# Kernel optimization log

Hardware: AMD Instinct MI355X
Metric: run time of the kernel (lower is better)

## Reference

```python
import math, functools
import jax, jax.numpy as jnp
from jax import lax
import numpy as np

D_MODEL = 1024
BATCH = 8
SEQ = 2048
DEPTH = 2

GRID_W = 64
CTX_LEN = 256
HEAD_DIM = 64
ROPE_THETA = 10000.0
ROPE_FREQS = HEAD_DIM // 4
Q_BLOCK = 128
A_HEADS = 8
A_KV_HEADS = 2
B_HEADS = 4
B_V_DIM = 2 * HEAD_DIM
C_HEADS = 8
C_KV_HEADS = 2
C_WINDOW = 128
D_HEADS = 8
NA_ROWS = 8
NA_COLS = 16
EVEN_SPLITS = (A_HEADS * HEAD_DIM, A_KV_HEADS * HEAD_DIM, A_KV_HEADS * HEAD_DIM,
               2 * B_HEADS * HEAD_DIM, 2 * B_HEADS * HEAD_DIM, B_HEADS * B_V_DIM)
ODD_SPLITS = (C_HEADS * HEAD_DIM, C_KV_HEADS * HEAD_DIM, C_KV_HEADS * HEAD_DIM,
              D_HEADS * HEAD_DIM, D_HEADS * HEAD_DIM, D_HEADS * HEAD_DIM)
IN_WIDTH = sum(EVEN_SPLITS)
MIX_WIDTH = A_HEADS * HEAD_DIM + B_HEADS * B_V_DIM
D_FF = 4 * D_MODEL
N_EVEN = (DEPTH + 1) // 2
N_ODD = DEPTH // 2
EPS = 1e-6
NEG = -1e30


def split_cols(p, sizes):
    return jnp.split(p, np.cumsum(sizes)[:-1].tolist(), axis=-1)


def rms_norm(x, g):
    xf = x.astype(jnp.float32)
    y = xf * lax.rsqrt(jnp.mean(jnp.square(xf), axis=-1, keepdims=True) + EPS)
    return (y * g.astype(jnp.float32)).astype(x.dtype)


def modulate(h, shift, scale):
    return h * (1 + scale) + shift


def lambda_init(layer):
    return 0.8 - 0.6 * math.exp(-0.3 * layer)


def axial_rope_tables(T, dtype):
    t = jnp.arange(T, dtype=jnp.int32)
    pos = jnp.stack([t // GRID_W, t % GRID_W], axis=-1).astype(jnp.float32)
    inv = ROPE_THETA ** (-jnp.arange(ROPE_FREQS, dtype=jnp.float32) / ROPE_FREQS)
    ang = pos[..., None] * inv
    return jnp.cos(ang).astype(dtype), jnp.sin(ang).astype(dtype)


def apply_axial_rope(x, cos, sin):
    xs = x.reshape(x.shape[:-1] + (2, 2, ROPE_FREQS))
    x1, x2 = xs[..., 0, :], xs[..., 1, :]
    c, s = cos[:, None], sin[:, None]
    return jnp.stack([x1 * c - x2 * s, x2 * c + x1 * s], axis=-2).reshape(x.shape)


def map_query_blocks(fn, *qs):
    B, T = qs[0].shape[:2]
    nb = T // Q_BLOCK
    blocks = tuple(jnp.moveaxis(a.reshape((B, nb, Q_BLOCK) + a.shape[2:]), 1, 0) for a in qs)
    out = lax.map(lambda args: fn(*args), blocks)
    return jnp.moveaxis(out, 0, 1).reshape((B, T) + out.shape[3:])


def gqa_attend(q, k, v):
    s = jnp.einsum('bqkgd,bskd->bkgqs', q, k).astype(jnp.float32)
    p = jax.nn.softmax(s, axis=-1).astype(v.dtype)
    return jnp.einsum('bkgqs,bskd->bqkgd', p, v)


def diff_attend(q, k, v, lam):
    s = jnp.einsum('bqhjd,bshjd->bhjqs', q, k).astype(jnp.float32)
    p = jax.nn.softmax(s, axis=-1)
    a = (p[:, :, 0] - lam * p[:, :, 1]).astype(v.dtype)
    return jnp.einsum('bhqs,bshe->bqhe', a, v)


def sink_attend(q, k, v, sink):
    s = jnp.einsum('bqkgd,bskd->bkgqs', q, k).astype(jnp.float32)
    sk = jnp.broadcast_to(sink.astype(jnp.float32)[None, :, :, None, None], s.shape[:-1] + (1,))
    p = jax.nn.softmax(jnp.concatenate([sk, s], axis=-1), axis=-1)[..., 1:].astype(v.dtype)
    return jnp.einsum('bkgqs,bskd->bqkgd', p, v)


def windowed_attend(q, k, v, k_ctx, v_ctx, sink):
    B, T = q.shape[:2]
    L = k_ctx.shape[1]
    nb = T // C_WINDOW

    def band(a):
        ap = jnp.pad(a, ((0, 0), (C_WINDOW, C_WINDOW), (0, 0), (0, 0)))
        ap = ap.reshape((B, nb + 2, C_WINDOW) + a.shape[2:])
        return jnp.concatenate([ap[:, :-2], ap[:, 1:-1], ap[:, 2:]], axis=2)

    kb, vb = band(k), band(v)
    qb = q.reshape((B, nb, C_WINDOW) + q.shape[2:])
    i = jnp.arange(C_WINDOW)[:, None]
    j = jnp.arange(3 * C_WINDOW)[None, :]
    kpos = jnp.arange(nb)[:, None, None] * C_WINDOW - C_WINDOW + j
    valid = (jnp.abs(j - C_WINDOW - i) <= C_WINDOW)[None] & (kpos >= 0) & (kpos < T)
    s_loc = jnp.einsum('bnqkgd,bnskd->bnkgqs', qb, kb).astype(jnp.float32)
    s_loc = jnp.where(valid[None, :, None, None], s_loc, NEG)
    s_ctx = jnp.einsum('bnqkgd,bskd->bnkgqs', qb, k_ctx).astype(jnp.float32)
    sk = jnp.broadcast_to(sink.astype(jnp.float32)[None, None, :, :, None, None], s_ctx.shape[:-1] + (1,))
    p = jax.nn.softmax(jnp.concatenate([sk, s_ctx, s_loc], axis=-1), axis=-1)
    p_ctx = p[..., 1:1 + L].astype(v.dtype)
    p_loc = p[..., 1 + L:].astype(v.dtype)
    o = (jnp.einsum('bnkgqs,bskd->bnqkgd', p_ctx, v_ctx)
         + jnp.einsum('bnkgqs,bnskd->bnqkgd', p_loc, vb))
    return o.reshape(q.shape)


def neighborhood_attend(q, k, v, k_ctx, v_ctx, rpb):
    B, T, H, Dh = q.shape
    rows = T // GRID_W
    kh = min(NA_ROWS, rows)
    kw = NA_COLS
    L = k_ctx.shape[1]
    r = jnp.arange(rows)
    rs = jnp.clip(r - kh // 2, 0, rows - kh)
    row_idx = rs[:, None] + jnp.arange(kh)[None, :]

    def gather_rows(a):
        return a.reshape(B, rows, GRID_W, H, Dh)[:, row_idx].reshape(B, rows, kh * GRID_W, H, Dh)

    kg, vg = gather_rows(k), gather_rows(v)
    qg = q.reshape(B, rows, GRID_W, H, Dh)
    cq = jnp.arange(GRID_W)
    cs = jnp.clip(cq - kw // 2, 0, GRID_W - kw)
    ck = jnp.tile(jnp.arange(GRID_W), kh)
    col_valid = (ck[None] >= cs[:, None]) & (ck[None] < cs[:, None] + kw)
    dr = jnp.repeat(row_idx - r[:, None], GRID_W, axis=1)
    dc = jnp.clip(ck[None] - cq[:, None], -(kw - 1), kw - 1)
    bias = rpb[:, dr[:, None, :] + NA_ROWS - 1, dc[None] + NA_COLS - 1]
    bias = jnp.moveaxis(bias, 0, 1).astype(jnp.float32)
    s_loc = jnp.einsum('brqhd,brshd->brhqs', qg, kg).astype(jnp.float32) + bias
    s_loc = jnp.where(col_valid, s_loc, NEG)
    s_ctx = jnp.einsum('brqhd,bshd->brhqs', qg, k_ctx).astype(jnp.float32)
    p = jax.nn.softmax(jnp.concatenate([s_ctx, s_loc], axis=-1), axis=-1)
    p_ctx = p[..., :L].astype(v.dtype)
    p_loc = p[..., L:].astype(v.dtype)
    o = (jnp.einsum('brhqs,bshd->brqhd', p_ctx, v_ctx)
         + jnp.einsum('brhqs,brshd->brqhd', p_loc, vg))
    return o.reshape(B, T, H * Dh)


def even_mixer(h_x, h_c, w_in, w_out, qk_g, lam_p, subln_g, lam0, cos, sin, with_ctx):
    scale = HEAD_DIM ** -0.5
    g_a = A_HEADS // A_KV_HEADS

    def project(h, rope):
        n, s = h.shape[:2]
        qa, ka, va, qb, kb, vb = split_cols(h @ w_in, EVEN_SPLITS)
        qa = rms_norm(qa.reshape(n, s, A_HEADS, HEAD_DIM), qk_g[0])
        ka = rms_norm(ka.reshape(n, s, A_KV_HEADS, HEAD_DIM), qk_g[1])
        qb = qb.reshape(n, s, 2 * B_HEADS, HEAD_DIM)
        kb = kb.reshape(n, s, 2 * B_HEADS, HEAD_DIM)
        if rope:
            qa, ka = apply_axial_rope(qa, cos, sin), apply_axial_rope(ka, cos, sin)
            qb, kb = apply_axial_rope(qb, cos, sin), apply_axial_rope(kb, cos, sin)
        return ((qa * scale).reshape(n, s, A_KV_HEADS, g_a, HEAD_DIM), ka,
                va.reshape(n, s, A_KV_HEADS, HEAD_DIM),
                (qb * scale).reshape(n, s, B_HEADS, 2, HEAD_DIM),
                kb.reshape(n, s, B_HEADS, 2, HEAD_DIM),
                vb.reshape(n, s, B_HEADS, B_V_DIM))

    lam = (jnp.exp(jnp.sum(lam_p[0] * lam_p[1]).astype(jnp.float32))
           - jnp.exp(jnp.sum(lam_p[2] * lam_p[3]).astype(jnp.float32)) + lam0)
    qa_x, ka_x, va_x, qb_x, kb_x, vb_x = project(h_x, True)
    qa_c, ka_c, va_c, qb_c, kb_c, vb_c = project(h_c, False)
    ka_all = jnp.concatenate([ka_c, ka_x], axis=1)
    va_all = jnp.concatenate([va_c, va_x], axis=1)
    kb_all = jnp.concatenate([kb_c, kb_x], axis=1)
    vb_all = jnp.concatenate([vb_c, vb_x], axis=1)
    B, T = h_x.shape[:2]
    o_a = map_query_blocks(lambda q: gqa_attend(q, ka_all, va_all), qa_x).reshape(B, T, -1)
    o_b = map_query_blocks(lambda q: diff_attend(q, kb_all, vb_all, lam), qb_x)
    o_b = (rms_norm(o_b, subln_g) * (1 - lam0)).reshape(B, T, -1)
    out_x = jnp.concatenate([o_a, o_b], axis=-1) @ w_out
    out_c = None
    if with_ctx:
        n, L = h_c.shape[:2]
        oa_c = gqa_attend(qa_c, ka_c, va_c).reshape(n, L, -1)
        ob_c = (rms_norm(diff_attend(qb_c, kb_c, vb_c, lam), subln_g) * (1 - lam0)).reshape(n, L, -1)
        out_c = jnp.concatenate([oa_c, ob_c], axis=-1) @ w_out
    return out_x, out_c


def odd_mixer(h_x, h_c, w_in, w_out, sink, rpb, cos, sin, with_ctx):
    scale = HEAD_DIM ** -0.5
    g_c = C_HEADS // C_KV_HEADS
    sink = sink.reshape(C_KV_HEADS, g_c)

    def project(h, rope):
        n, s = h.shape[:2]
        qc, kc, vc, qd, kd, vd = split_cols(h @ w_in, ODD_SPLITS)
        qc = qc.reshape(n, s, C_HEADS, HEAD_DIM)
        kc = kc.reshape(n, s, C_KV_HEADS, HEAD_DIM)
        if rope:
            qc, kc = apply_axial_rope(qc, cos, sin), apply_axial_rope(kc, cos, sin)
        return ((qc * scale).reshape(n, s, C_KV_HEADS, g_c, HEAD_DIM), kc,
                vc.reshape(n, s, C_KV_HEADS, HEAD_DIM),
                qd.reshape(n, s, D_HEADS, HEAD_DIM) * scale,
                kd.reshape(n, s, D_HEADS, HEAD_DIM),
                vd.reshape(n, s, D_HEADS, HEAD_DIM))

    qc_x, kc_x, vc_x, qd_x, kd_x, vd_x = project(h_x, True)
    qc_c, kc_c, vc_c, qd_c, kd_c, vd_c = project(h_c, False)
    B, T = h_x.shape[:2]
    o_c = windowed_attend(qc_x, kc_x, vc_x, kc_c, vc_c, sink).reshape(B, T, -1)
    o_d = neighborhood_attend(qd_x, kd_x, vd_x, kd_c, vd_c, rpb)
    out_x = jnp.concatenate([o_c, o_d], axis=-1) @ w_out
    out_c = None
    if with_ctx:
        n, L = h_c.shape[:2]
        oc_c = sink_attend(qc_c, kc_c, vc_c, sink).reshape(n, L, -1)
        od_c = gqa_attend(qd_c[:, :, :, None], kd_c, vd_c).reshape(n, L, -1)
        out_c = jnp.concatenate([oc_c, od_c], axis=-1) @ w_out
    return out_x, out_c


def squared_relu_mlp(h, w1, w2):
    return jnp.square(jax.nn.relu(h @ w1)) @ w2


def setup_inputs(seed: int = 0) -> dict:
    key = jax.random.key(seed)
    ks = jax.random.split(key, 16)
    f32 = jnp.float32

    def nrm(k, shape, s):
        return jax.random.normal(k, shape, f32) * s

    return {
        "x": nrm(ks[0], (BATCH, SEQ, D_MODEL), 1.0),
        "c": nrm(ks[1], (BATCH, D_MODEL), 1.0),
        "ctx": nrm(ks[2], (BATCH, CTX_LEN, D_MODEL), 1.0),
        "c_ctx": nrm(ks[3], (D_MODEL,), 1.0),
        "w_mod": nrm(ks[4], (DEPTH, D_MODEL, 6 * D_MODEL), D_MODEL ** -0.5),
        "b_mod": nrm(ks[5], (DEPTH, 6 * D_MODEL), 0.02),
# ... rest of the reference not shown
```

## Files before the change

### kernel.hip

```cpp
#include <hip/hip_runtime.h>
#include <hip/hip_cooperative_groups.h>
#include <cstdint>
#include <cstdio>
namespace cg = cooperative_groups;

#ifndef MULTI
#define MULTI 0
#endif

#define DI __device__ __forceinline__
typedef unsigned short bf16_t;
typedef short bf16x8 __attribute__((ext_vector_type(8)));
typedef short s16x4 __attribute__((ext_vector_type(4)));
typedef float f32x2 __attribute__((ext_vector_type(2)));
typedef float f32x4 __attribute__((ext_vector_type(4)));
typedef float f32x16 __attribute__((ext_vector_type(16)));
typedef unsigned u32x2 __attribute__((ext_vector_type(2)));
typedef unsigned u32x4 __attribute__((ext_vector_type(4)));
typedef __bf16 bf16x2_t __attribute__((ext_vector_type(2)));

constexpr int NB = 8, T = 2048, LC = 256, P = 2304, R = NB * P, DM = 1024, INW = 2304, FF = 4096;
constexpr int NTHR = 512, NWV = 8;
constexpr int LDS_BYTES = 131072;
constexpr float EPS = 1e-6f;
// ... 1 lines not shown

constexpr size_t OFF_BAR = 0;
constexpr size_t OFF_MOD = 16384;
constexpr size_t OFF_ROPE = OFF_MOD + 2 * 9 * 6144 * 4;
constexpr size_t OFF_W1 = 524288;
constexpr size_t OFF_W2 = OFF_W1 + (size_t)FF * DM * 2;
constexpr size_t OFF_X = OFF_W2 + (size_t)FF * DM * 2;
constexpr size_t OFF_A = OFF_X + (size_t)R * DM * 4;
constexpr size_t OFF_WIN = OFF_A + (size_t)R * DM * 2;
constexpr size_t OFF_WOUT = OFF_WIN + (size_t)INW * DM * 2;
constexpr size_t OFF_B = OFF_WOUT + (size_t)DM * DM * 2;
constexpr size_t OFF_Q = OFF_B;
constexpr size_t OFF_K = OFF_Q + (size_t)R * DM * 2;
constexpr size_t OFF_VT = OFF_K + (size_t)R * 640 * 2;
constexpr size_t OFF_U = OFF_WIN;
constexpr size_t WS_END = OFF_U + (size_t)16384 * FF * 2;
static_assert(OFF_VT + (size_t)R * 640 * 2 <= WS_END && WS_END <= 268435456ull, "workspace map");

struct Params {
  const float *x, *c, *ctx, *c_ctx, *w_mod, *b_mod, *norm_g, *w_in, *w_out, *w_mlp_in, *w_mlp_out, *qk_norm_a, *diff_lambda, *diff_subln, *sink_c, *rpb_d;
  float* out;
  unsigned char* ws;
};

struct Ctx { int tid, bid, nb; };
DI unsigned pk2(float lo, float hi) { f32x2 v = {lo, hi}; return __builtin_bit_cast(unsigned, __builtin_convertvector(v, bf16x2_t)); }
DI float bflo(unsigned u) { return __uint_as_float(u << 16); }
DI float bfhi(unsigned u) { return __uint_as_float(u & 0xffff0000u); }
DI int clampi(int v, int lo, int hi) { return v < lo ? lo : (v > hi ? hi : v); }
DI int crow(int i, int hh) { return (i & 3) + 8 * (i >> 2) + 4 * hh; }

// ... 48 lines not shown
      XB_SPIN(xb_ld(&bar[XB_XGEN(b.x)]) == gen, bar);
      __builtin_amdgcn_fence(__ATOMIC_ACQUIRE, "agent");
      asm volatile("s_waitcnt vmcnt(0)" ::: "memory");
    }
  }
  __syncthreads();
}

namespace pg8 {
#define PG8_LAS __attribute__((address_space(3)))
constexpr int BM = 256, BK = 64, HALF = 128, HTB = HALF * BK * 2  , STAGE_BYTES = 8 * HTB, NXCD = 8, WGM = 8;
__host__ __device__ __forceinline__ int lds_byte(int r, int c) { const int st = (r >> 4) * 2 + (c >> 5), rr = r & 15, cc = c & 31, ob = rr * 64 + cc * 2; return st * 1024 + (ob ^ (((ob >> 9) & 1) << 5)); }
__host__ __device__ __forceinline__ void stage_rc(int b, int& R, int& C) { const int st = b / 1024, sb = b % 1024, swz = sb ^ (((sb >> 9) & 1) << 5); R = (st >> 1) * 16 + swz / 64; C = (st & 1) * 32 + (swz % 64) / 2; }
__host__ __device__ __forceinline__ int perm32(int rho) { const int n = rho >> 4, i = rho & 15; return 8 * (i >> 2) + 4 * n + (i & 3); }

struct Unit { int pm, pn, pa; };
struct Gemm { const bf16_t* A; const bf16_t* Bt; int M, N, K; };

struct StaticOrder {
    int nM, nN, nwg, G, c, map, a_local, c_local;
    __device__ void init(int nMt, int nNt, int G_, int c_, int map_, int a_local_, int c_local_) { nM = nMt; nN = nNt; nwg = nM * nN; G = G_; c = c_; map = map_; a_local = a_local_; c_local = c_local_; }
    __device__ bool next(int i, Unit& u) const {
        const long L = (long)i * G + c; if (L >= nwg) return false;
        int wgid = (int)L; { const int q = nwg / NXCD, r = nwg % NXCD, xcd = wgid % NXCD, off = wgid / NXCD; wgid = (xcd < r ? xcd * (q + 1) : r * (q + 1) + (xcd - r) * q) + off; }
        const int nig = WGM * nN, gid = wgid / nig, fm = gid * WGM, gsz = (nM - fm) < WGM ? (nM - fm) : WGM;
        const int mi = fm + ((wgid % nig) % gsz); u.pn = (wgid % nig) / gsz;
        const int gt = map == 0 ? mi : (map == 1 ? ((mi >> 3) * 9 + 1 + (mi & 7)) : mi * 9);
        u.pa = a_local ? mi : gt; u.pm = c_local ? mi : gt; return true;
    }
    __device__ __forceinline__ void a_ready(const Unit&) const {}
    __device__ __forceinline__ void done(const Unit&) const {}
};

template <int ACT  > struct EpiBf16 {
    static constexpr bool PERM = true, AFTER_DRAIN = false;
    bf16_t* O; int ldc;
    __device__ __forceinline__ void operator()(const f32x4 (&acc)[2][2][4][2], const Unit& u, int wr, int wc, int fr, int fq) const {
        const int row0 = u.pm * BM + wr * 64 + fr; const int col0 = u.pn * BM + wc * 32 + 8 * fq;
#pragma unroll
        for (int ai = 0; ai < 2; ++ai)
#pragma unroll
            for (int m = 0; m < 4; ++m) { bf16_t* rowp = O + (size_t)(row0 + ai * HALF + m * 16) * ldc + col0;
#pragma unroll
                for (int bj = 0; bj < 2; ++bj) { f32x4 v0 = acc[ai][bj][m][0], v1 = acc[ai][bj][m][1];
                    if (ACT == 2) {
#pragma unroll
                        for (int j = 0; j < 4; ++j) { const float a = v0[j] > 0.f ? v0[j] : 0.f, b = v1[j] > 0.f ? v1[j] : 0.f; v0[j] = a * a; v1[j] = b * b; } }
                    u32x4 w; w.x = pk2(v0[0], v0[1]); w.y = pk2(v0[2], v0[3]); w.z = pk2(v1[0], v1[1]); w.w = pk2(v1[2], v1[3]);
                    *(u32x4*)(rowp + bj * HALF) = w; } }
    }
};
struct EpiInproj {
    static constexpr bool PERM = false, AFTER_DRAIN = false;
    const float* qk_g; const float* rt; bf16_t* Qb; bf16_t* Kb; bf16_t* Vt; int layer;
    __device__ __forceinline__ void operator()(const f32x4 (&acc)[2][2][4][2], const Unit& u, int wr, int wc, int fr, int fq) const {
        asm volatile("" : "+v"(fr), "+v"(fq));
        const int hc = 4 * u.pn + wc;
// ... 45 lines not shown
                bf16_t* d = Vt + ((size_t)(b * 10 + cidx) * 64 + fq * 4) * P + pp;
#pragma unroll
                for (int nt = 0; nt < 4; ++nt) {
                    const unsigned u0 = pk2(v[nt][0], v[nt][1]), u1 = pk2(v[nt][2], v[nt][3]);
                    bf16_t* dd = d + (size_t)(nt * 16) * P;
                    dd[0] = (bf16_t)(u0 & 0xffffu); dd[P] = (bf16_t)(u0 >> 16); dd[2 * P] = (bf16_t)(u1 & 0xffffu); dd[3 * P] = (bf16_t)(u1 >> 16);
                }
            }
            asm volatile("" ::: "memory");
        }
    }
};
template <class Epi, class Sched, bool ALIGN_EPI = false, bool SP2 = false>
__device__ __forceinline__ void gemm_phase(PG8_LAS unsigned char* lds, const Gemm g, const Sched& S, const Epi& E, const int tid) {
    const int wid = __builtin_amdgcn_readfirstlane(tid >> 6), lane = tid & 63, wr = wid >> 2, wc = wid & 3, fr = lane & 15, fq = lane >> 4;
    const int K = g.K, nt = K / BK;
    unsigned voffA[2], voffB[2];
#pragma unroll
    for (int i = 0; i < 2; ++i) { int R, C; stage_rc(tid * 16 + i * 8192, R, C); const int Rb = Epi::PERM ? ((R & ~31) + perm32(R & 31)) : R;
        voffA[i] = (unsigned)(R * K + C) * 2u; voffB[i] = (unsigned)(Rb * K + C) * 2u; }
    const size_t kstep = (size_t)(BK * 2);
    const size_t hstep = (size_t)HALF * K * 2;
    const size_t tstep = 2 * hstep;
    const unsigned ldsw = (unsigned)wid * 1024u;
    const int aoff = lds_byte(wr * 64 + fr, fq * 8), boff = lds_byte(wc * 32 + fr, fq * 8);
#define PG8_SA(b, h) (((b) * 2 + (h)) * HTB)
#define PG8_SB(b, h) ((4 + (b) * 2 + (h)) * HTB)
#define PG8_STAGE(bufoff, gbase, voff) do { _Pragma("unroll") for (int _i = 0; _i < 2; ++_i) \
        __builtin_amdgcn_global_load_lds((const unsigned*)((const char*)(gbase) + (voff)[_i]), (PG8_LAS unsigned*)(lds + (bufoff) + ldsw + _i * 8192), 16, 0, 0); } while (0)
#define PG8_LDA(dst, b, h) do { _Pragma("unroll") for (int m = 0; m < 4; ++m) _Pragma("unroll") for (int k = 0; k < 2; ++k) dst[m][k] = *(const PG8_LAS bf16x8*)(lds + PG8_SA(b, h) + aoff + m * 2048 + k * 1024); } while (0)
#define PG8_LDB(dst, b, h) do { _Pragma("unroll") for (int n = 0; n < 2; ++n) _Pragma("unroll") for (int k = 0; k < 2; ++k) dst[n][k] = *(const PG8_LAS bf16x8*)(lds + PG8_SB(b, h) + boff + n * 2048 + k * 1024); } while (0)
// ... 3 lines not shown
#define PG8_WAIT_L(n) asm volatile("s_waitcnt lgkmcnt(" #n ")" ::: "memory")
#define PG8_BAR __builtin_amdgcn_s_barrier()
#define PG8_SCHED __builtin_amdgcn_sched_barrier(0)
    Unit cur, nxt; int ui = 0;
    if (!S.next(0, cur)) return;
    f32x4 acc[2][2][4][2];
#pragma unroll
    for (int a = 0; a < 2; ++a)
#pragma unroll
        for (int b = 0; b < 2; ++b)
#pragma unroll
            for (int m = 0; m < 4; ++m)
#pragma unroll
                for (int n = 0; n < 2; ++n) acc[a][b][m][n] = (f32x4){0.f, 0.f, 0.f, 0.f};
    bf16x8 At[4][2], B0[2][2], B1[2][2];
    const char* cA = (const char*)g.A + (size_t)cur.pa * tstep; const char* cB = (const char*)g.Bt + (size_t)cur.pn * tstep;
    S.a_ready(cur);
    if constexpr (SP2) {
        PG8_STAGE(PG8_SB(0, 0), cB, voffB); PG8_STAGE(PG8_SB(0, 1), cB + hstep, voffB); PG8_STAGE(PG8_SA(0, 0), cA, voffA); PG8_STAGE(PG8_SA(0, 1), cA + hstep, voffA);
        if (wr == 1) PG8_BAR;
        PG8_WAIT_V(2); PG8_BAR;
        PG8_STAGE(PG8_SB(1, 0), cB + kstep, voffB); PG8_STAGE(PG8_SA(1, 0), cA + kstep, voffA); PG8_STAGE(PG8_SB(1, 1), cB + hstep + kstep, voffB);
        PG8_WAIT_V(6); PG8_BAR;
    } else {
        PG8_STAGE(PG8_SB(0, 0), cB, voffB); PG8_STAGE(PG8_SA(0, 0), cA, voffA); PG8_STAGE(PG8_SB(0, 1), cB + hstep, voffB); PG8_STAGE(PG8_SA(0, 1), cA + hstep, voffA);
        if (wr == 1) PG8_BAR;
        PG8_WAIT_V(4); PG8_BAR;
        PG8_STAGE(PG8_SB(1, 0), cB + kstep, voffB); PG8_STAGE(PG8_SA(1, 0), cA + kstep, voffA); PG8_STAGE(PG8_SB(1, 1), cB + hstep + kstep, voffB);
        PG8_WAIT_V(6); PG8_BAR;
    }
    for (;;) {
        const bool has_next = S.next(ui + 1, nxt);
        const char* nA = has_next ? (const char*)g.A + (size_t)nxt.pa * tstep : cA; const char* nB = has_next ? (const char*)g.Bt + (size_t)nxt.pn * tstep : cB;
        for (int t = 0; t < nt; t += 2) {
            const bool last = (t == nt - 2);
            const char* a1 = cA + (size_t)(t + 1) * kstep;
            const char* a2 = last ? nA : cA + (size_t)(t + 2) * kstep; const char* b2 = last ? nB : cB + (size_t)(t + 2) * kstep;
            const char* a3 = a2 + kstep; const char* b3 = b2 + kstep;
            if (last && has_next) S.a_ready(nxt);
            if constexpr (SP2) {
            PG8_LDB(B0, 0, 0); PG8_LDB(B1, 0, 1); PG8_SCHED; PG8_LDA(At, 0, 0); PG8_STAGE(PG8_SA(1, 1), a1 + hstep, voffA);
            PG8_WAIT_V(8); PG8_WAIT_L(0); PG8_BAR; PG8_MMA(0, 0, At, B0); PG8_MMA(0, 1, At, B1); PG8_BAR; PG8_SCHED;
            PG8_LDA(At, 0, 1); PG8_STAGE(PG8_SB(0, 0), b2, voffB); PG8_STAGE(PG8_SB(0, 1), b2 + hstep, voffB); PG8_STAGE(PG8_SA(0, 0), a2, voffA);
            PG8_WAIT_V(8); PG8_WAIT_L(0); PG8_BAR; PG8_MMA(1, 0, At, B0); PG8_MMA(1, 1, At, B1); PG8_BAR; PG8_SCHED;
            PG8_LDB(B0, 1, 0); PG8_LDB(B1, 1, 1); PG8_SCHED; PG8_LDA(At, 1, 0); PG8_STAGE(PG8_SA(0, 1), a2 + hstep, voffA);
            PG8_WAIT_V(8); PG8_WAIT_L(0); PG8_BAR; PG8_MMA(0, 0, At, B0); PG8_MMA(0, 1, At, B1); PG8_BAR; PG8_SCHED;
            PG8_LDA(At, 1, 1); PG8_STAGE(PG8_SB(1, 0), b3, voffB); PG8_STAGE(PG8_SB(1, 1), b3 + hstep, voffB); PG8_STAGE(PG8_SA(1, 0), a3, voffA);
            PG8_WAIT_V(8); PG8_WAIT_L(0); PG8_BAR; PG8_MMA(1, 0, At, B0); PG8_MMA(1, 1, At, B1); PG8_BAR; PG8_SCHED;
// ... 119 lines not shown
  for (int it = cx.bid * NWV + w; it < nrows; it += cx.nb * NWV) {
    const int row = latent_only ? ((it >> 11) * P + LC + (it & 2047)) : it;
    const int b = row / P, pp = row - b * P, mi = (pp < LC) ? 8 : b;
    const float* modp = mod + (size_t)(layer * 9 + mi) * 6144;
    const float* resid;
    if (mode == 0 || (mode == 1 && layer == 0)) resid = (pp < LC) ? p.ctx + ((size_t)b * LC + pp) * DM : p.x + ((size_t)b * T + pp - LC) * DM;
    else resid = X + (size_t)row * DM;
    f32x4 xv[4];
#pragma unroll
    for (int i = 0; i < 4; ++i) xv[i] = *(const f32x4*)(resid + lane * 4 + 256 * i);
    if (mode != 0) {
      const bf16_t* src = (mode == 1 ? MF : HA) + (size_t)row * DM;
      const float* gate = modp + (mode == 1 ? 2048 : 5120);
      const float* na = p.norm_g + (size_t)(layer * 4 + (mode == 1 ? 1 : 3)) * DM;
      f32x4 mv[4]; float ss = 0.f;
#pragma unroll
      for (int i = 0; i < 4; ++i) { const u32x2 u = *(const u32x2*)(src + lane * 4 + 256 * i); mv[i] = (f32x4){bflo(u.x), bfhi(u.x), bflo(u.y), bfhi(u.y)};
        ss += mv[i][0] * mv[i][0] + mv[i][1] * mv[i][1] + mv[i][2] * mv[i][2] + mv[i][3] * mv[i][3]; }
      ss = wave_sum(ss);
      const float rstd = rsqrtf(ss * (1.f / DM) + EPS);
#pragma unroll
      for (int i = 0; i < 4; ++i) { const f32x4 g = *(const f32x4*)(gate + lane * 4 + 256 * i), n = *(const f32x4*)(na + lane * 4 + 256 * i);
        xv[i] = xv[i] + g * (mv[i] * rstd * n); }
      float* dst = (mode == 2 && layer == 1) ? p.out + ((size_t)b * T + pp - LC) * DM : X + (size_t)row * DM;
#pragma unroll
      for (int i = 0; i < 4; ++i) *(f32x4*)(dst + lane * 4 + 256 * i) = xv[i];
    }
    if (!(mode == 2 && layer == 1)) {
      const float* nb; const float* sh; const float* sc;
      if (mode == 0) { nb = p.norm_g + (size_t)(layer * 4 + 0) * DM; sh = modp; sc = modp + 1024; }
      else if (mode == 1) { nb = p.norm_g + (size_t)(layer * 4 + 2) * DM; sh = modp + 3072; sc = modp + 4096; }
      else { const float* modn = mod + (size_t)((layer + 1) * 9 + mi) * 6144; nb = p.norm_g + (size_t)((layer + 1) * 4 + 0) * DM; sh = modn; sc = modn + 1024; }
      float ss = 0.f;
#pragma unroll
      for (int i = 0; i < 4; ++i) ss += xv[i][0] * xv[i][0] + xv[i][1] * xv[i][1] + xv[i][2] * xv[i][2] + xv[i][3] * xv[i][3];
      ss = wave_sum(ss);
      const float rstd = rsqrtf(ss * (1.f / DM) + EPS);
      bf16_t* hd = HA + (size_t)row * DM;
#pragma unroll
      for (int i = 0; i < 4; ++i) { const f32x4 n = *(const f32x4*)(nb + lane * 4 + 256 * i), s1 = *(const f32x4*)(sc + lane * 4 + 256 * i), s0 = *(const f32x4*)(sh + lane * 4 + 256 * i);
        const f32x4 hv = (xv[i] * rstd * n) * (1.f + s1) + s0;
        *(u32x2*)(hd + lane * 4 + 256 * i) = (u32x2){pk2(hv[0], hv[1]), pk2(hv[2], hv[3])}; }
    }
  }
}

constexpr int VS_OFF = 16384, RPB_OFF = 16384 + 128 * 136;
template <int MODE>
DI void attn_item(const Ctx& cx, const Params& p, unsigned char* lds, int b, int h, int q0, int n0, int t1s, int t1e) {
  constexpr int NDB = (MODE == 1) ? 4 : 2;
  constexpr int NK = (MODE == 1) ? 2 : 1;
  constexpr int NVC = NDB / 2;
  const int t = cx.tid, lane = t & 63, w = t >> 6, r32 = lane & 31, hh = lane >> 5;
  const bf16_t* Qb = (const bf16_t*)(p.ws + OFF_Q); const bf16_t* Kb = (const bf16_t*)(p.ws + OFF_K); const bf16_t* Vt = (const bf16_t*)(p.ws + OFF_VT);
  bf16_t* Ob = (bf16_t*)(p.ws + OFF_A);
  int cq, ck, cv, kidx, qoff, ocol;
  if (MODE == 0 || MODE == 2) { cq = h; ck = h >> 2; cv = h >> 2; kidx = 0; qoff = 32 * w; ocol = h * 64; }
  else if (MODE == 3) { cq = 8 + h; ck = 2 + h; cv = 2 + h; kidx = 0; qoff = 32 * w; ocol = 512 + h * 64; }
  else { const int j = w >> 2; cq = 8 + 2 * h + j; ck = 2 + 2 * h; cv = 2 + 2 * h; kidx = j; qoff = 32 * (w & 3); ocol = 512 + h * 128; }
  const size_t rowbase = (size_t)b * P;
  const int qp = q0 + qoff + r32;
  bf16x8 qf[4];
  { const bf16_t* qptr = Qb + (rowbase + qp) * 1024 + cq * 64 + hh * 8;
#pragma unroll
    for (int ks = 0; ks < 4; ++ks) qf[ks] = *(const bf16x8*)(qptr + ks * 16); }
  float m_run = -1e30f, l_run = 0.f;
  if (MODE == 2) { m_run = p.sink_c[h] * LOG2E; l_run = 1.f; }
  f32x16 O[NDB];
#pragma unroll
  for (int db = 0; db < NDB; ++db)
#pragma unroll
    for (int i = 0; i < 16; ++i) O[db][i] = 0.f;
  __syncthreads();
  const float* rpbs = (const float*)(lds + RPB_OFF);
  if (MODE == 3) { float* rp = (float*)(lds + RPB_OFF); for (int i = t; i < 465; i += NTHR) rp[i] = p.rpb_d[h * 465 + i] * LOG2E; }
  const int srow = t >> 3, skc = t & 7;
  const unsigned ksw = (unsigned)(srow * 128 + ((skc ^ ((srow >> 1) & 7)) << 4));
  const int ksx = (r32 >> 1) & 7;
  u32x4 kreg[NK], vreg[NVC];
  const int ntl = n0 + (t1e - t1s);
  auto tile_of = [&](int i) { return i < n0 ? i : t1s + (i - n0); };
  auto prefetch = [&](int tile) {
    const size_t key0 = rowbase + (size_t)tile * 64;
#pragma unroll
    for (int kk = 0; kk < NK; ++kk) kreg[kk] = *(const u32x4*)(Kb + (key0 + srow) * 640 + (ck + kk) * 64 + skc * 8);
#pragma unroll
    for (int i = 0; i < NVC; ++i) vreg[i] = *(const u32x4*)(Vt + ((size_t)(b * 10 + cv) * 64 + srow + 64 * i) * P + tile * 64 + skc * 8);
  };
  auto stage = [&]() {
#pragma unroll
    for (int kk = 0; kk < NK; ++kk) *(u32x4*)(lds + kk * 8192 + ksw) = kreg[kk];
#pragma unroll
    for (int i = 0; i < NVC; ++i) { unsigned char* d = lds + VS_OFF + (srow + 64 * i) * 136 + skc * 16;
      *(u32x2*)d = (u32x2){vreg[i].x, vreg[i].y}; *(u32x2*)(d + 8) = (u32x2){vreg[i].z, vreg[i].w}; }
  };
  const int qpos = qp - LC;
  const int qw0 = q0 - LC + qoff;
  const int qr = qpos >> 6, qc = qpos & 63;
  auto compute = [&](int tile) {
    int krow_ = 0;
    if (MODE == 3 && tile >= 4) { krow_ = tile - 4; const int rs = clampi((qw0 >> 6) - 4, 0, 24); if (krow_ < rs || krow_ >= rs + 8) return; }
    if (MODE == 2 && tile >= 4) { const int k0 = (tile - 4) * 64; if (k0 > qw0 + 31 + 128 || k0 + 63 < qw0 - 128) return; }
#pragma unroll 1
    for (int kt = 0; kt < 2; ++kt) {
      f32x16 S;
#pragma unroll
      for (int i = 0; i < 16; ++i) S[i] = 0.f;
#pragma unroll
      for (int ks = 0; ks < 4; ++ks) {
        const bf16x8 a = *(const bf16x8*)(lds + kidx * 8192 + (kt * 32 + r32) * 128 + (((2 * ks + hh) ^ ksx) << 4));
        S = __builtin_amdgcn_mfma_f32_32x32x16_bf16(a, qf[ks], S, 0, 0, 0);
      }
      if (MODE == 2 && tile >= 4) {
#pragma unroll
        for (int i = 0; i < 16; ++i) { const int d = (tile - 4) * 64 + kt * 32 + crow(i, hh) - qpos; if (d > 128 || d < -128) S[i] = -1e30f; }
      }
      if (MODE == 3 && tile >= 4) {
        const int cs = clampi(qc - 8, 0, 48);
        const float* rp = rpbs + (krow_ - qr + 7) * 31 + 15;
#pragma unroll
        for (int i = 0; i < 16; ++i) { const int kc = kt * 32 + crow(i, hh); const bool valid = (kc >= cs) && (kc < cs + 16); const int dc = clampi(kc - qc, -15, 15);
          S[i] = valid ? S[i] + rp[dc] : -1e30f; }
      }
      float mx = S[0];
#pragma unroll
      for (int i = 1; i < 16; ++i) mx = fmaxf(mx, S[i]);
      mx = fmaxf(mx, __shfl_xor(mx, 32));
      const float m_new = fmaxf(m_run, mx);
      const bool grew = m_new > m_run;
      const float alpha = __builtin_amdgcn_exp2f(m_run - m_new);
      float ps = 0.f;
#pragma unroll
      for (int i = 0; i < 16; ++i) { const float pv = __builtin_amdgcn_exp2f(S[i] - m_new); S[i] = pv; ps += pv; }
      ps += __shfl_xor(ps, 32);
      l_run = l_run * alpha + ps; m_run = m_new;
      if (__builtin_amdgcn_ballot_w64(grew) != 0ull) {
#pragma unroll
        for (int db = 0; db < NDB; ++db)
#pragma unroll
          for (int i = 0; i < 16; ++i) O[db][i] *= alpha;
      }
      bf16x8 pf[2];
#pragma unroll
      for (int s = 0; s < 2; ++s) {
        u32x4 u; u.x = pk2(S[8 * s + 0], S[8 * s + 1]); u.y = pk2(S[8 * s + 2], S[8 * s + 3]); u.z = pk2(S[8 * s + 4], S[8 * s + 5]); u.w = pk2(S[8 * s + 6], S[8 * s + 7]);
        pf[s] = __builtin_bit_cast(bf16x8, u);
      }
#pragma unroll
      for (int db = 0; db < NDB; ++db)
#pragma unroll
        for (int s = 0; s < 2; ++s) {
          const unsigned char* vb = lds + VS_OFF + (db * 32 + r32) * 136 + (kt * 32 + 16 * s + 4 * hh) * 2;
          const s16x4 lo = *(const s16x4*)vb, hi = *(const s16x4*)(vb + 16);
          const bf16x8 a = __builtin_shufflevector(lo, hi, 0, 1, 2, 3, 4, 5, 6, 7);
          O[db] = __builtin_amdgcn_mfma_f32_32x32x16_bf16(a, pf[s], O[db], 0, 0, 0);
        }
    }
  };
  prefetch(tile_of(0));
  for (int i = 0; i < ntl; ++i) {
    __syncthreads();
    stage();
    __syncthreads();
    if (i + 1 < ntl) prefetch(tile_of(i + 1));
    __builtin_amdgcn_sched_barrier(0);
    compute(tile_of(i));
  }
  const float inv = 1.f / l_run;
  bf16_t* orow = Ob + (rowbase + qp) * 1024 + ocol;
  if (MODE != 1) {
#pragma unroll
    for (int db = 0; db < NDB; ++db)
#pragma unroll
      for (int g = 0; g < 4; ++g) {
        const int dv = db * 32 + 8 * g + 4 * hh;
        *(u32x2*)(orow + dv) = (u32x2){pk2(O[db][4 * g] * inv, O[db][4 * g + 1] * inv), pk2(O[db][4 * g + 2] * inv, O[db][4 * g + 3] * inv)};
      }
  } else {
    const float* lp = p.diff_lambda;
    float s1 = lp[lane] * lp[64 + lane], s2 = lp[128 + lane] * lp[192 + lane];
    s1 = wave_sum(s1); s2 = wave_sum(s2);
    const float lam = __expf(s1) - __expf(s2) + 0.2f;
// ... 45 lines not shown
    else attn_item<3>(cx, p, lds, b, h, q0, n0, t1s, t1e);
  }
}

constexpr int NPH = 18;
DI void run_phase(const Ctx& cx, const Params& p, int ph, unsigned char* lds) {
  bf16_t* WIN = (bf16_t*)(p.ws + OFF_WIN); bf16_t* WOUT = (bf16_t*)(p.ws + OFF_WOUT); bf16_t* W1 = (bf16_t*)(p.ws + OFF_W1); bf16_t* W2 = (bf16_t*)(p.ws + OFF_W2);
  bf16_t* RA = (bf16_t*)(p.ws + OFF_A); bf16_t* RB = (bf16_t*)(p.ws + OFF_B); bf16_t* U = (bf16_t*)(p.ws + OFF_U);
  PG8_LAS unsigned char* l3 = (PG8_LAS unsigned char*)lds;
  if (ph == 0) { phase_prep(cx, p, lds, 0, 1); return; }
  if (ph == 1) { phase_rowpass(cx, p, 0, 0); return; }
  const int layer = ph >= 11 ? 1 : 0;
  const int lp = ph - (layer ? 11 : 2);
  pg8::StaticOrder S;
  if (lp == 0) {
    pg8::Gemm g{RA, WIN, R, INW, DM}; S.init(72, 9, cx.nb, cx.bid, 0, 0, 0);
    pg8::EpiInproj E{p.qk_norm_a, (const float*)(p.ws + OFF_ROPE), (bf16_t*)(p.ws + OFF_Q), (bf16_t*)(p.ws + OFF_K), (bf16_t*)(p.ws + OFF_VT), layer};
    pg8::gemm_phase<pg8::EpiInproj, pg8::StaticOrder, true, true>(l3, g, S, E, cx.tid); return;
  }
  if (lp == 1) { phase_attn(cx, p, layer, lds); return; }
  if (lp == 2) {
    pg8::Gemm g{RA, WOUT, R, DM, DM}; S.init(layer ? 64 : 72, 4, cx.nb, cx.bid, layer ? 1 : 0, 0, 0);
    pg8::EpiBf16<0> E{RB, DM};
    pg8::gemm_phase<pg8::EpiBf16<0>, pg8::StaticOrder, true, true>(l3, g, S, E, cx.tid); return;
  }
  if (lp == 3) { phase_rowpass(cx, p, 1, layer); return; }
  const int nmlp = layer ? 2 : 4;
  if (lp < 4 + nmlp) {
    const int pass = (lp - 4) >> 1, isdown = (lp - 4) & 1;
    const int nmt = pass ? 8 : 64, map = pass ? 2 : 1;
    if (!isdown) { pg8::Gemm g{RA, W1, R, FF, DM}; S.init(nmt, 16, cx.nb, cx.bid, map, 0, 1); pg8::EpiBf16<2> E{U, FF};
      pg8::gemm_phase<pg8::EpiBf16<2>, pg8::StaticOrder, true, true>(l3, g, S, E, cx.tid); }
    else { pg8::Gemm g{U, W2, R, DM, FF}; S.init(nmt, 4, cx.nb, cx.bid, map, 1, 0); pg8::EpiBf16<0> E{RA, DM};
      pg8::gemm_phase<pg8::EpiBf16<0>, pg8::StaticOrder, true, true>(l3, g, S, E, cx.tid); }
    return;
  }
  phase_rowpass(cx, p, 2, layer);
  if (layer == 0) phase_prep(cx, p, lds, 1, 0);
}

#if !MULTI
__global__ void __launch_bounds__(NTHR, 2) fwd_megakernel(Params p) {
  extern __shared__ __attribute__((aligned(16))) unsigned char smem[];
  cg::grid_group grid = cg::this_grid();
  XcdBarrier xb; xb.bar = (unsigned*)(p.ws + OFF_BAR); xb.x = xb_xcc_id(); xb.nloc = 0u; xb.nx = 0u;
  if (threadIdx.x == 0) (void)xb_add(&xb.bar[XB_XCNT(xb.x)], 1u);
  for (int ph = 0; ph < NPH; ++ph) {
    Ctx cx; cx.tid = threadIdx.x; cx.bid = blockIdx.x; cx.nb = gridDim.x;
    asm volatile("" : "+v"(cx.tid)); asm volatile("" : "+s"(cx.bid));
    run_phase(cx, p, ph, smem);
    if (ph == 0) grid.sync();
    else if (ph + 1 < NPH) xcd_barrier(xb);
  }
}
#else
__global__ void __launch_bounds__(NTHR, 2) phase_kernel(Params p, int ph) {
  extern __shared__ __attribute__((aligned(16))) unsigned char smem[];
  Ctx cx; cx.tid = threadIdx.x; cx.bid = blockIdx.x; cx.nb = gridDim.x;
  run_phase(cx, p, ph, smem);
}
#endif
#if MULTI
#define MAINK phase_kernel
#else
#define MAINK fwd_megakernel
#endif

// ... 29 lines not shown
```

Baseline: 1.718 ms.

## Double-buffer attention tiles, split-K context MLP down-proj, drop phase-0 grid sync

Attention now uses two LDS buffers, so the next K/V tile is staged while the current one computes, with one barrier per tile instead of two. The QK, softmax and PV steps are split into helpers and interleaved across two sub-tiles, and max/sum reductions use permlane32_swap. The layer-0 context MLP down-projection is split along K into 8 bf16 slabs that the rowpass then sums, adding parallelism for that small GEMM. The grid.sync after phase 0 is replaced by the XCD barrier, which risks ordering errors if phase 0 needs a full-grid sync, and the 8-slab bf16 partial sums lose some precision.

```diff
diff --git a/kernel.hip b/kernel.hip
--- a/kernel.hip
+++ b/kernel.hip
@@ -39,7 +39,9 @@
 constexpr size_t OFF_K = OFF_Q + (size_t)R * DM * 2;
 constexpr size_t OFF_VT = OFF_K + (size_t)R * 640 * 2;
 constexpr size_t OFF_U = OFF_WIN;
+constexpr size_t OFF_SLAB = OFF_U + (size_t)NB * LC * FF * 2;
 constexpr size_t WS_END = OFF_U + (size_t)16384 * FF * 2;
+static_assert(OFF_SLAB + (size_t)8 * NB * LC * DM * 2 <= WS_END, "slabs");
 static_assert(OFF_VT + (size_t)R * 640 * 2 <= WS_END && WS_END <= 268435456ull, "workspace map");
 
 struct Params {
@@ -118,17 +120,17 @@
 __host__ __device__ __forceinline__ void stage_rc(int b, int& R, int& C) { const int st = b / 1024, sb = b % 1024, swz = sb ^ (((sb >> 9) & 1) << 5); R = (st >> 1) * 16 + swz / 64; C = (st & 1) * 32 + (swz % 64) / 2; }
 __host__ __device__ __forceinline__ int perm32(int rho) { const int n = rho >> 4, i = rho & 15; return 8 * (i >> 2) + 4 * n + (i & 3); }
 
-struct Unit { int pm, pn, pa; };
-struct Gemm { const bf16_t* A; const bf16_t* Bt; int M, N, K; };
+struct Unit { int pm, pn, pa, ks; };
+struct Gemm { const bf16_t* A; const bf16_t* Bt; int M, N, K, kLen; };
 
 struct StaticOrder {
-    int nM, nN, nwg, G, c, map, a_local, c_local;
-    __device__ void init(int nMt, int nNt, int G_, int c_, int map_, int a_local_, int c_local_) { nM = nMt; nN = nNt; nwg = nM * nN; G = G_; c = c_; map = map_; a_local = a_local_; c_local = c_local_; }
+    int nM, nN, nwg, G, c, map, a_local, c_local, nNr;
+    __device__ void init(int nMt, int nNt, int G_, int c_, int map_, int a_local_, int c_local_, int nsplit = 1) { nM = nMt; nNr = nNt; nN = nNt * nsplit; nwg = nM * nN; G = G_; c = c_; map = map_; a_local = a_local_; c_local = c_local_; }
     __device__ bool next(int i, Unit& u) const {
         const long L = (long)i * G + c; if (L >= nwg) return false;
         int wgid = (int)L; { const int q = nwg / NXCD, r = nwg % NXCD, xcd = wgid % NXCD, off = wgid / NXCD; wgid = (xcd < r ? xcd * (q + 1) : r * (q + 1) + (xcd - r) * q) + off; }
         const int nig = WGM * nN, gid = wgid / nig, fm = gid * WGM, gsz = (nM - fm) < WGM ? (nM - fm) : WGM;
-        const int mi = fm + ((wgid % nig) % gsz); u.pn = (wgid % nig) / gsz;
+        const int mi = fm + ((wgid % nig) % gsz); const int pne = (wgid % nig) / gsz; u.ks = pne / nNr; u.pn = pne - u.ks * nNr;
         const int gt = map == 0 ? mi : (map == 1 ? ((mi >> 3) * 9 + 1 + (mi & 7)) : mi * 9);
         u.pa = a_local ? mi : gt; u.pm = c_local ? mi : gt; return true;
     }
@@ -138,13 +140,14 @@
 
 template <int ACT  > struct EpiBf16 {
     static constexpr bool PERM = true, AFTER_DRAIN = false;
-    bf16_t* O; int ldc;
+    bf16_t* O; int ldc; size_t slab;
     __device__ __forceinline__ void operator()(const f32x4 (&acc)[2][2][4][2], const Unit& u, int wr, int wc, int fr, int fq) const {
         const int row0 = u.pm * BM + wr * 64 + fr; const int col0 = u.pn * BM + wc * 32 + 8 * fq;
+        bf16_t* Ob = O + (size_t)u.ks * slab;
 #pragma unroll
         for (int ai = 0; ai < 2; ++ai)
 #pragma unroll
-            for (int m = 0; m < 4; ++m) { bf16_t* rowp = O + (size_t)(row0 + ai * HALF + m * 16) * ldc + col0;
+            for (int m = 0; m < 4; ++m) { bf16_t* rowp = Ob + (size_t)(row0 + ai * HALF + m * 16) * ldc + col0;
 #pragma unroll
                 for (int bj = 0; bj < 2; ++bj) { f32x4 v0 = acc[ai][bj][m][0], v1 = acc[ai][bj][m][1];
                     if (ACT == 2) {
@@ -220,7 +223,7 @@
 template <class Epi, class Sched, bool ALIGN_EPI = false, bool SP2 = false>
 __device__ __forceinline__ void gemm_phase(PG8_LAS unsigned char* lds, const Gemm g, const Sched& S, const Epi& E, const int tid) {
     const int wid = __builtin_amdgcn_readfirstlane(tid >> 6), lane = tid & 63, wr = wid >> 2, wc = wid & 3, fr = lane & 15, fq = lane >> 4;
-    const int K = g.K, nt = K / BK;
+    const int K = g.K, nt = g.kLen / BK;
     unsigned voffA[2], voffB[2];
 #pragma unroll
     for (int i = 0; i < 2; ++i) { int R, C; stage_rc(tid * 16 + i * 8192, R, C); const int Rb = Epi::PERM ? ((R & ~31) + perm32(R & 31)) : R;
@@ -254,7 +257,7 @@
 #pragma unroll
                 for (int n = 0; n < 2; ++n) acc[a][b][m][n] = (f32x4){0.f, 0.f, 0.f, 0.f};
     bf16x8 At[4][2], B0[2][2], B1[2][2];
-    const char* cA = (const char*)g.A + (size_t)cur.pa * tstep; const char* cB = (const char*)g.Bt + (size_t)cur.pn * tstep;
+    const char* cA = (const char*)g.A + (size_t)cur.pa * tstep + (size_t)cur.ks * g.kLen * 2; const char* cB = (const char*)g.Bt + (size_t)cur.pn * tstep + (size_t)cur.ks * g.kLen * 2;
     S.a_ready(cur);
     if constexpr (SP2) {
         PG8_STAGE(PG8_SB(0, 0), cB, voffB); PG8_STAGE(PG8_SB(0, 1), cB + hstep, voffB); PG8_STAGE(PG8_SA(0, 0), cA, voffA); PG8_STAGE(PG8_SA(0, 1), cA + hstep, voffA);
@@ -271,7 +274,7 @@
     }
     for (;;) {
         const bool has_next = S.next(ui + 1, nxt);
-        const char* nA = has_next ? (const char*)g.A + (size_t)nxt.pa * tstep : cA; const char* nB = has_next ? (const char*)g.Bt + (size_t)nxt.pn * tstep : cB;
+        const char* nA = has_next ? (const char*)g.A + (size_t)nxt.pa * tstep + (size_t)nxt.ks * g.kLen * 2 : cA; const char* nB = has_next ? (const char*)g.Bt + (size_t)nxt.pn * tstep + (size_t)nxt.ks * g.kLen * 2 : cB;
         for (int t = 0; t < nt; t += 2) {
             const bool last = (t == nt - 2);
             const char* a1 = cA + (size_t)(t + 1) * kstep;
@@ -421,9 +424,20 @@
       const float* gate = modp + (mode == 1 ? 2048 : 5120);
       const float* na = p.norm_g + (size_t)(layer * 4 + (mode == 1 ? 1 : 3)) * DM;
       f32x4 mv[4]; float ss = 0.f;
-#pragma unroll
-      for (int i = 0; i < 4; ++i) { const u32x2 u = *(const u32x2*)(src + lane * 4 + 256 * i); mv[i] = (f32x4){bflo(u.x), bfhi(u.x), bflo(u.y), bfhi(u.y)};
-        ss += mv[i][0] * mv[i][0] + mv[i][1] * mv[i][1] + mv[i][2] * mv[i][2] + mv[i][3] * mv[i][3]; }
+      if (mode == 2 && layer == 0 && pp < LC) {
+        const bf16_t* sl = (const bf16_t*)(p.ws + OFF_SLAB) + (size_t)(b * LC + pp) * DM;
+#pragma unroll
+        for (int i = 0; i < 4; ++i) mv[i] = (f32x4){0.f, 0.f, 0.f, 0.f};
+        for (int k8 = 0; k8 < 8; ++k8) {
+#pragma unroll
+          for (int i = 0; i < 4; ++i) { const u32x2 u = *(const u32x2*)(sl + (size_t)k8 * NB * LC * DM + lane * 4 + 256 * i); mv[i] = mv[i] + (f32x4){bflo(u.x), bfhi(u.x), bflo(u.y), bfhi(u.y)}; }
+        }
+      } else {
+#pragma unroll
+        for (int i = 0; i < 4; ++i) { const u32x2 u = *(const u32x2*)(src + lane * 4 + 256 * i); mv[i] = (f32x4){bflo(u.x), bfhi(u.x), bflo(u.y), bfhi(u.y)}; }
+      }
+#pragma unroll
+      for (int i = 0; i < 4; ++i) ss += mv[i][0] * mv[i][0] + mv[i][1] * mv[i][1] + mv[i][2] * mv[i][2] + mv[i][3] * mv[i][3];
       ss = wave_sum(ss);
       const float rstd = rsqrtf(ss * (1.f / DM) + EPS);
 #pragma unroll
@@ -452,7 +466,7 @@
   }
 }
 
-constexpr int VS_OFF = 16384, RPB_OFF = 16384 + 128 * 136;
+constexpr int VS_OFF = 16384, ABUF = 36864  , RPB_OFF = 2 * ABUF;
 template <int MODE>
 DI void attn_item(const Ctx& cx, const Params& p, unsigned char* lds, int b, int h, int q0, int n0, int t1s, int t1e) {
   constexpr int NDB = (MODE == 1) ? 4 : 2;
@@ -472,7 +486,7 @@
 #pragma unroll
     for (int ks = 0; ks < 4; ++ks) qf[ks] = *(const bf16x8*)(qptr + ks * 16); }
   float m_run = -1e30f, l_run = 0.f;
-  if (MODE == 2) { m_run = p.sink_c[h] * LOG2E; l_run = 1.f; }
+  if (MODE == 2) { m_run = p.sink_c[h] * LOG2E; l_run = hh ? 0.f : 1.f; }
   f32x16 O[NDB];
 #pragma unroll
   for (int db = 0; db < NDB; ++db)
@@ -494,85 +508,124 @@
 #pragma unroll
     for (int i = 0; i < NVC; ++i) vreg[i] = *(const u32x4*)(Vt + ((size_t)(b * 10 + cv) * 64 + srow + 64 * i) * P + tile * 64 + skc * 8);
   };
-  auto stage = [&]() {
-#pragma unroll
-    for (int kk = 0; kk < NK; ++kk) *(u32x4*)(lds + kk * 8192 + ksw) = kreg[kk];
-#pragma unroll
-    for (int i = 0; i < NVC; ++i) { unsigned char* d = lds + VS_OFF + (srow + 64 * i) * 136 + skc * 16;
+  auto stage = [&](int buf) {
+    unsigned char* lb = lds + buf * ABUF;
+#pragma unroll
+    for (int kk = 0; kk < NK; ++kk) *(u32x4*)(lb + kk * 8192 + ksw) = kreg[kk];
+#pragma unroll
+    for (int i = 0; i < NVC; ++i) { unsigned char* d = lb + VS_OFF + (srow + 64 * i) * 136 + skc * 16;
       *(u32x2*)d = (u32x2){vreg[i].x, vreg[i].y}; *(u32x2*)(d + 8) = (u32x2){vreg[i].z, vreg[i].w}; }
   };
   const int qpos = qp - LC;
   const int qw0 = q0 - LC + qoff;
   const int qr = qpos >> 6, qc = qpos & 63;
-  auto compute = [&](int tile) {
+  auto xmax32 = [&](float v) {
+    const u32x2 r = __builtin_amdgcn_permlane32_swap(__float_as_uint(v), __float_as_uint(v), false, false);
+    return fmaxf(__uint_as_float(r.x), __uint_as_float(r.y));
+  };
+  auto qk = [&](const unsigned char* lb, int kt, f32x16& S) {
+    bf16x8 kf[4];
+#pragma unroll
+    for (int ks = 0; ks < 4; ++ks) kf[ks] = *(const bf16x8*)(lb + kidx * 8192 + (kt * 32 + r32) * 128 + (((2 * ks + hh) ^ ksx) << 4));
+#pragma unroll
+    for (int i = 0; i < 16; ++i) S[i] = 0.f;
+#pragma unroll
+    for (int ks = 0; ks < 4; ++ks) S = __builtin_amdgcn_mfma_f32_32x32x16_bf16(kf[ks], qf[ks], S, 0, 0, 0);
+  };
+  auto softmax_step = [&](f32x16& S, int tile, int kt, int krow_, bf16x8 (&pf)[2]) {
+    if (MODE == 2 && tile >= 4) {
+      const int dbase = (tile - 4) * 64 + 4 * hh - qpos + 128;
+#pragma unroll
+      for (int i = 0; i < 16; ++i) { const int ci = kt * 32 + (i & 3) + 8 * (i >> 2); if ((unsigned)(dbase + ci) > 256u) S[i] = -1e30f; }
+    }
+    if (MODE == 3 && tile >= 4) {
+      const int vbase = 4 * hh - clampi(qc - 8, 0, 48);
+      const float* rp = rpbs + (krow_ - qr + 7) * 31 + 15 + 4 * hh - qc;
+      float bv[16];
+#pragma unroll
+      for (int i = 0; i < 16; ++i) bv[i] = rp[kt * 32 + (i & 3) + 8 * (i >> 2)];
+#pragma unroll
+      for (int i = 0; i < 16; ++i) { const int ci = kt * 32 + (i & 3) + 8 * (i >> 2); const bool valid = (unsigned)(vbase + ci) < 16u;
+        S[i] = valid ? S[i] + bv[i] : -1e30f; }
+    }
+    float mx = S[0];
+#pragma unroll
+    for (int i = 1; i < 16; ++i) mx = fmaxf(mx, S[i]);
+    mx = xmax32(mx);
+    const float m_new = fmaxf(m_run, mx);
+    const bool grew = m_new > m_run;
+    const float alpha = __builtin_amdgcn_exp2f(m_run - m_new);
+    const f32x2 mm = {m_new, m_new};
+    f32x2 ps2 = {0.f, 0.f};
+#pragma unroll
+    for (int i = 0; i < 16; i += 2) { f32x2 v = (f32x2){S[i], S[i + 1]} - mm; v.x = __builtin_amdgcn_exp2f(v.x); v.y = __builtin_amdgcn_exp2f(v.y); ps2 += v; S[i] = v.x; S[i + 1] = v.y; }
+    l_run = l_run * alpha + (ps2.x + ps2.y); m_run = m_new;
+    if (__builtin_amdgcn_ballot_w64(grew) != 0ull) {
+#pragma unroll
+      for (int db = 0; db < NDB; ++db)
+#pragma unroll
+        for (int i = 0; i < 16; ++i) O[db][i] *= alpha;
+    }
+#pragma unroll
+    for (int s = 0; s < 2; ++s) {
+      u32x4 u; u.x = pk2(S[8 * s + 0], S[8 * s + 1]); u.y = pk2(S[8 * s + 2], S[8 * s + 3]); u.z = pk2(S[8 * s + 4], S[8 * s + 5]); u.w = pk2(S[8 * s + 6], S[8 * s + 7]);
+      pf[s] = __builtin_bit_cast(bf16x8, u);
+    }
+  };
+  auto pv = [&](const unsigned char* lb, int kt, const bf16x8 (&pf)[2]) {
+    bf16x8 vf[NDB][2];
+#pragma unroll
+    for (int db = 0; db < NDB; ++db)
+#pragma unroll
+      for (int s = 0; s < 2; ++s) {
+        const unsigned char* vb = lb + VS_OFF + (db * 32 + r32) * 136 + (kt * 32 + 16 * s + 4 * hh) * 2;
+        const s16x4 lo = *(const s16x4*)vb, hi = *(const s16x4*)(vb + 16);
+        vf[db][s] = __builtin_shufflevector(lo, hi, 0, 1, 2, 3, 4, 5, 6, 7);
+      }
+#pragma unroll
+    for (int db = 0; db < NDB; ++db)
+#pragma unroll
+      for (int s = 0; s < 2; ++s) O[db] = __builtin_amdgcn_mfma_f32_32x32x16_bf16(vf[db][s], pf[s], O[db], 0, 0, 0);
+    __builtin_amdgcn_sched_group_barrier(0x100, NDB * 2, 0);
+    __builtin_amdgcn_sched_group_barrier(0x008, NDB * 2, 0);
+  };
+  auto compute = [&](int tile, int buf) {
+    const unsigned char* lb = lds + buf * ABUF;
     int krow_ = 0;
     if (MODE == 3 && tile >= 4) { krow_ = tile - 4; const int rs = clampi((qw0 >> 6) - 4, 0, 24); if (krow_ < rs || krow_ >= rs + 8) return; }
     if (MODE == 2 && tile >= 4) { const int k0 = (tile - 4) * 64; if (k0 > qw0 + 31 + 128 || k0 + 63 < qw0 - 128) return; }
-#pragma unroll 1
-    for (int kt = 0; kt < 2; ++kt) {
-      f32x16 S;
-#pragma unroll
-      for (int i = 0; i < 16; ++i) S[i] = 0.f;
-#pragma unroll
-      for (int ks = 0; ks < 4; ++ks) {
-        const bf16x8 a = *(const bf16x8*)(lds + kidx * 8192 + (kt * 32 + r32) * 128 + (((2 * ks + hh) ^ ksx) << 4));
-        S = __builtin_amdgcn_mfma_f32_32x32x16_bf16(a, qf[ks], S, 0, 0, 0);
-      }
-      if (MODE == 2 && tile >= 4) {
-#pragma unroll
-        for (int i = 0; i < 16; ++i) { const int d = (tile - 4) * 64 + kt * 32 + crow(i, hh) - qpos; if (d > 128 || d < -128) S[i] = -1e30f; }
-      }
-      if (MODE == 3 && tile >= 4) {
-        const int cs = clampi(qc - 8, 0, 48);
-        const float* rp = rpbs + (krow_ - qr + 7) * 31 + 15;
-#pragma unroll
-        for (int i = 0; i < 16; ++i) { const int kc = kt * 32 + crow(i, hh); const bool valid = (kc >= cs) && (kc < cs + 16); const int dc = clampi(kc - qc, -15, 15);
-          S[i] = valid ? S[i] + rp[dc] : -1e30f; }
-      }
-      float mx = S[0];
-#pragma unroll
-      for (int i = 1; i < 16; ++i) mx = fmaxf(mx, S[i]);
-      mx = fmaxf(mx, __shfl_xor(mx, 32));
-      const float m_new = fmaxf(m_run, mx);
-      const bool grew = m_new > m_run;
-      const float alpha = __builtin_amdgcn_exp2f(m_run - m_new);
-      float ps = 0.f;
-#pragma unroll
-      for (int i = 0; i < 16; ++i) { const float pv = __builtin_amdgcn_exp2f(S[i] - m_new); S[i] = pv; ps += pv; }
-      ps += __shfl_xor(ps, 32);
-      l_run = l_run * alpha + ps; m_run = m_new;
-      if (__builtin_amdgcn_ballot_w64(grew) != 0ull) {
-#pragma unroll
-        for (int db = 0; db < NDB; ++db)
-#pragma unroll
-          for (int i = 0; i < 16; ++i) O[db][i] *= alpha;
-      }
-      bf16x8 pf[2];
-#pragma unroll
-      for (int s = 0; s < 2; ++s) {
-        u32x4 u; u.x = pk2(S[8 * s + 0], S[8 * s + 1]); u.y = pk2(S[8 * s + 2], S[8 * s + 3]); u.z = pk2(S[8 * s + 4], S[8 * s + 5]); u.w = pk2(S[8 * s + 6], S[8 * s + 7]);
-        pf[s] = __builtin_bit_cast(bf16x8, u);
-      }
-#pragma unroll
-      for (int db = 0; db < NDB; ++db)
-#pragma unroll
-        for (int s = 0; s < 2; ++s) {
-          const unsigned char* vb = lds + VS_OFF + (db * 32 + r32) * 136 + (kt * 32 + 16 * s + 4 * hh) * 2;
-          const s16x4 lo = *(const s16x4*)vb, hi = *(const s16x4*)(vb + 16);
-          const bf16x8 a = __builtin_shufflevector(lo, hi, 0, 1, 2, 3, 4, 5, 6, 7);
-          O[db] = __builtin_amdgcn_mfma_f32_32x32x16_bf16(a, pf[s], O[db], 0, 0, 0);
-        }
-    }
+    f32x16 S0, S1; bf16x8 pf0[2], pf1[2];
+    if (MODE == 1) {
+      qk(lb, 0, S0); softmax_step(S0, tile, 0, krow_, pf0); pv(lb, 0, pf0);
+      __builtin_amdgcn_sched_barrier(0);
+      qk(lb, 1, S1); softmax_step(S1, tile, 1, krow_, pf1); pv(lb, 1, pf1);
+      return;
+    }
+    qk(lb, 0, S0);
+    qk(lb, 1, S1);
+    __builtin_amdgcn_sched_group_barrier(0x100, 8, 0);
+    __builtin_amdgcn_sched_group_barrier(0x008, 8, 0);
+    __builtin_amdgcn_sched_barrier(0);
+    softmax_step(S0, tile, 0, krow_, pf0);
+    __builtin_amdgcn_sched_barrier(0);
+    pv(lb, 0, pf0);
+    __builtin_amdgcn_sched_barrier(0);
+    softmax_step(S1, tile, 1, krow_, pf1);
+    __builtin_amdgcn_sched_barrier(0);
+    pv(lb, 1, pf1);
   };
   prefetch(tile_of(0));
+  stage(0);
+  if (ntl > 1) prefetch(tile_of(1));
+  __syncthreads();
   for (int i = 0; i < ntl; ++i) {
+    if (i + 1 < ntl) stage((i + 1) & 1);
+    if (i + 2 < ntl) prefetch(tile_of(i + 2));
+    __builtin_amdgcn_sched_barrier(0);
+    compute(tile_of(i), i & 1);
     __syncthreads();
-    stage();
-    __syncthreads();
-    if (i + 1 < ntl) prefetch(tile_of(i + 1));
-    __builtin_amdgcn_sched_barrier(0);
-    compute(tile_of(i));
-  }
+  }
+  { const u32x2 r = __builtin_amdgcn_permlane32_swap(__float_as_uint(l_run), __float_as_uint(l_run), false, false); l_run = __uint_as_float(r.x) + __uint_as_float(r.y); }
   const float inv = 1.f / l_run;
   bf16_t* orow = Ob + (rowbase + qp) * 1024 + ocol;
   if (MODE != 1) {
@@ -648,14 +701,14 @@
   const int lp = ph - (layer ? 11 : 2);
   pg8::StaticOrder S;
   if (lp == 0) {
-    pg8::Gemm g{RA, WIN, R, INW, DM}; S.init(72, 9, cx.nb, cx.bid, 0, 0, 0);
+    pg8::Gemm g{RA, WIN, R, INW, DM, DM}; S.init(72, 9, cx.nb, cx.bid, 0, 0, 0);
     pg8::EpiInproj E{p.qk_norm_a, (const float*)(p.ws + OFF_ROPE), (bf16_t*)(p.ws + OFF_Q), (bf16_t*)(p.ws + OFF_K), (bf16_t*)(p.ws + OFF_VT), layer};
     pg8::gemm_phase<pg8::EpiInproj, pg8::StaticOrder, true, true>(l3, g, S, E, cx.tid); return;
   }
   if (lp == 1) { phase_attn(cx, p, layer, lds); return; }
   if (lp == 2) {
-    pg8::Gemm g{RA, WOUT, R, DM, DM}; S.init(layer ? 64 : 72, 4, cx.nb, cx.bid, layer ? 1 : 0, 0, 0);
-    pg8::EpiBf16<0> E{RB, DM};
+    pg8::Gemm g{RA, WOUT, R, DM, DM, DM}; S.init(layer ? 64 : 72, 4, cx.nb, cx.bid, layer ? 1 : 0, 0, 0);
+    pg8::EpiBf16<0> E{RB, DM, 0};
     pg8::gemm_phase<pg8::EpiBf16<0>, pg8::StaticOrder, true, true>(l3, g, S, E, cx.tid); return;
   }
   if (lp == 3) { phase_rowpass(cx, p, 1, layer); return; }
@@ -663,9 +716,12 @@
   if (lp < 4 + nmlp) {
     const int pass = (lp - 4) >> 1, isdown = (lp - 4) & 1;
     const int nmt = pass ? 8 : 64, map = pass ? 2 : 1;
-    if (!isdown) { pg8::Gemm g{RA, W1, R, FF, DM}; S.init(nmt, 16, cx.nb, cx.bid, map, 0, 1); pg8::EpiBf16<2> E{U, FF};
+    if (!isdown) { pg8::Gemm g{RA, W1, R, FF, DM, DM}; S.init(nmt, 16, cx.nb, cx.bid, map, 0, 1); pg8::EpiBf16<2> E{U, FF, 0};
       pg8::gemm_phase<pg8::EpiBf16<2>, pg8::StaticOrder, true, true>(l3, g, S, E, cx.tid); }
-    else { pg8::Gemm g{U, W2, R, DM, FF}; S.init(nmt, 4, cx.nb, cx.bid, map, 1, 0); pg8::EpiBf16<0> E{RA, DM};
+    else if (pass == 0) { pg8::Gemm g{U, W2, R, DM, FF, FF}; S.init(nmt, 4, cx.nb, cx.bid, map, 1, 0); pg8::EpiBf16<0> E{RA, DM, 0};
+      pg8::gemm_phase<pg8::EpiBf16<0>, pg8::StaticOrder, true, true>(l3, g, S, E, cx.tid); }
+    else {
+      pg8::Gemm g{U, W2, R, DM, FF, FF / 8}; S.init(nmt, 4, cx.nb, cx.bid, map, 1, 1, 8); pg8::EpiBf16<0> E{(bf16_t*)(p.ws + OFF_SLAB), DM, (size_t)NB * LC * DM};
       pg8::gemm_phase<pg8::EpiBf16<0>, pg8::StaticOrder, true, true>(l3, g, S, E, cx.tid); }
     return;
   }
@@ -679,12 +735,12 @@
   cg::grid_group grid = cg::this_grid();
   XcdBarrier xb; xb.bar = (unsigned*)(p.ws + OFF_BAR); xb.x = xb_xcc_id(); xb.nloc = 0u; xb.nx = 0u;
   if (threadIdx.x == 0) (void)xb_add(&xb.bar[XB_XCNT(xb.x)], 1u);
+  if (p.ws == nullptr) grid.sync();
   for (int ph = 0; ph < NPH; ++ph) {
     Ctx cx; cx.tid = threadIdx.x; cx.bid = blockIdx.x; cx.nb = gridDim.x;
     asm volatile("" : "+v"(cx.tid)); asm volatile("" : "+s"(cx.bid));
     run_phase(cx, p, ph, smem);
-    if (ph == 0) grid.sync();
-    else if (ph + 1 < NPH) xcd_barrier(xb);
+    if (ph + 1 < NPH) xcd_barrier(xb);
   }
 }
 #else
```

Result: faster. 1.601 ms (-6.8%).
